# Kernel tuning notes

Measured on AMD Instinct MI355X. Metric: run time of the kernel, lower is better.

The kernel has to match this reference:

```python
import math, functools
import jax, jax.numpy as jnp
from jax import lax

D_MODEL = 2048
BATCH = 4
SEQ = 4096
DEPTH = 2
DEC_BATCH = 16
DEC_SEQ = 16
PAST_LEN = 2048

CHUNK = 64
N_BRANCH = 3
BRANCH_WIDTH = 1024
POOL_WIDTH = BRANCH_WIDTH
POOL_WINDOWS = (2, 4, 8, 16)
POOL_GROUPS = len(POOL_WINDOWS)
POOL_GROUP_DIM = POOL_WIDTH // POOL_GROUPS
POOL_HIST = max(POOL_WINDOWS) - 1
RWKV_WIDTH = BRANCH_WIDTH
RWKV_HEAD = 64
RWKV_HEADS = RWKV_WIDTH // RWKV_HEAD
DECAY_RANK = 64
ICLR_RANK = 64
SHIFT_WIDTH = 3 * RWKV_WIDTH + DECAY_RANK + ICLR_RANK
GN_EPS = 64e-5
ATT_HEADS = 16
ATT_KV_HEADS = 4
ATT_GROUP = ATT_HEADS // ATT_KV_HEADS
ATT_HEAD_DIM = 64
ATT_WIDTH = ATT_HEADS * ATT_HEAD_DIM
KV_WIDTH = ATT_KV_HEADS * ATT_HEAD_DIM
WINDOW = 128
BAND_CHUNKS = WINDOW // CHUNK
BAND_KEYS = (BAND_CHUNKS + 1) * CHUNK
ATT_SCALE = ATT_HEAD_DIM ** -0.5
N_BUCKETS = 32
MAX_DISTANCE = 128
NEG_INF = -1e30
RMS_EPS = 1e-6
OFF_POOL = 0
OFF_SHIFT = OFF_POOL + POOL_WIDTH
OFF_Q = OFF_SHIFT + SHIFT_WIDTH
OFF_K = OFF_Q + ATT_WIDTH
OFF_V = OFF_K + KV_WIDTH
OFF_GATE = OFF_V + KV_WIDTH
OFF_MERGE = OFF_GATE + N_BRANCH * BRANCH_WIDTH
IN_WIDTH = OFF_MERGE + N_BRANCH * D_MODEL


def rms_norm(x, g):
    xf = x.astype(jnp.float32)
    y = xf * lax.rsqrt(jnp.mean(xf * xf, axis=-1, keepdims=True) + RMS_EPS)
    return (y * g.astype(jnp.float32)).astype(x.dtype)


def t5_bucket(rel):
    half = N_BUCKETS // 2
    n = -rel
    ret = jnp.where(n < 0, half, 0)
    n = jnp.abs(n)
    max_exact = half // 2
    large = max_exact + (jnp.log(jnp.maximum(n, 1).astype(jnp.float32) / max_exact)
                         / math.log(MAX_DISTANCE / max_exact) * (half - max_exact)).astype(jnp.int32)
    large = jnp.minimum(large, half - 1)
    return ret + jnp.where(n < max_exact, n, large)


def rel_bias(table, rel):
    return jnp.transpose(table[t5_bucket(rel)], (2, 0, 1)).astype(jnp.float32)


def sink_softmax(logits, sink):
    sink = jnp.broadcast_to(sink.astype(jnp.float32), logits.shape[:-1] + (1,))
    return jax.nn.softmax(jnp.concatenate([logits, sink], axis=-1), axis=-1)[..., :-1]


def pool_mix(u, hist, pos0):
    T = u.shape[1]
    ext = jnp.concatenate([hist.astype(u.dtype), u], axis=1).astype(jnp.float32)
    cs = jnp.concatenate([jnp.zeros_like(ext[:, :1]), jnp.cumsum(ext, axis=1)], axis=1)
    end = cs[:, POOL_HIST + 1:]
    pos = pos0 + jnp.arange(T)
    outs = []
    for g, w in enumerate(POOL_WINDOWS):
        sl = slice(g * POOL_GROUP_DIM, (g + 1) * POOL_GROUP_DIM)
        s = end[..., sl] - cs[:, POOL_HIST + 1 - w:POOL_HIST + 1 - w + T, sl]
        cnt = jnp.minimum(w, pos + 1).astype(jnp.float32)[None, :, None]
        outs.append(s / cnt)
    return (jnp.concatenate(outs, axis=-1) - u.astype(jnp.float32)).astype(u.dtype)


def rwkv_scan(r, w, k, v, a, b, s0):
    def step(s, inp):
        r_t, w_t, k_t, v_t, a_t, b_t = inp
        sa = jnp.einsum('bhij,bhj->bhi', s, a_t)
        s = s * w_t[:, :, None, :] + sa[..., None] * b_t[:, :, None, :] + v_t[..., None] * k_t[:, :, None, :]
        return s, jnp.einsum('bhij,bhj->bhi', s, r_t)
    xs = tuple(jnp.moveaxis(z, 1, 0) for z in (r, w, k, v, a, b))
    s, ys = lax.scan(step, s0, xs)
    return jnp.moveaxis(ys, 0, 1), s


def rwkv_branch(p, prev_row, s0, mu, w0, w_up, a0, a_up, k_k, k_a, r_k, gn_w, gn_b):
    B, T, _ = p.shape
    W = RWKV_WIDTH
    prev = jnp.concatenate([prev_row[:, None, :].astype(p.dtype), p[:, :-1]], axis=1)
    xs = p + (prev - p) * mu
    r, k, v = xs[..., :W], xs[..., W:2 * W], xs[..., 2 * W:3 * W]
    wd, ad = xs[..., 3 * W:3 * W + DECAY_RANK], xs[..., 3 * W + DECAY_RANK:]
    w_log = -jax.nn.softplus(-(w0 + jnp.tanh(wd) @ w_up)) - 0.5
    decay = jnp.exp(-jnp.exp(w_log.astype(jnp.float32)))
    a = jax.nn.sigmoid(a0 + ad @ a_up)
    heads = lambda z: z.astype(jnp.float32).reshape(B, T, RWKV_HEADS, RWKV_HEAD)
    kk = heads(k * k_k)
    kk = kk / jnp.maximum(jnp.sqrt(jnp.sum(kk * kk, axis=-1, keepdims=True)), 1e-12)
    k = k * (1 + (a - 1) * k_a)
    rh, kh, vh, ah, wh = heads(r), heads(k), heads(v), heads(a), heads(decay)
    y, s = rwkv_scan(rh, wh, kh, vh, -kk, kk * ah, s0.astype(jnp.float32))
    mean = jnp.mean(y, axis=-1, keepdims=True)
    var = jnp.mean(jnp.square(y - mean), axis=-1, keepdims=True)
    y = ((y - mean) * lax.rsqrt(var + GN_EPS)).reshape(B, T, W) * gn_w.astype(jnp.float32) + gn_b.astype(jnp.float32)
    bonus = jnp.sum(rh * kh * r_k.astype(jnp.float32).reshape(RWKV_HEADS, RWKV_HEAD), axis=-1, keepdims=True) * vh
    y = y + bonus.reshape(B, T, W)
    return y.astype(p.dtype), s


def swa_prompt(q, k, v, sink, bias):
    B, T = q.shape[:2]
    nc = T // CHUNK
    qb = q.reshape(B, nc, CHUNK, ATT_KV_HEADS, ATT_GROUP, ATT_HEAD_DIM)

    def band(z):
        zb = z.reshape(B, nc, CHUNK, ATT_KV_HEADS, ATT_HEAD_DIM)
        zp = jnp.pad(zb, ((0, 0), (BAND_CHUNKS, 0), (0, 0), (0, 0), (0, 0)))
        return jnp.concatenate([zp[:, i:i + nc] for i in range(BAND_CHUNKS + 1)], axis=2)

    kb, vb = band(k), band(v)
    logits = jnp.einsum('bnqkgd,bnskd->bnkgqs', qb, kb).astype(jnp.float32) * ATT_SCALE
    logits = logits + bias.reshape(ATT_KV_HEADS, ATT_GROUP, CHUNK, BAND_KEYS)
    key_chunk = jnp.arange(nc)[:, None] - BAND_CHUNKS + jnp.arange(BAND_KEYS)[None, :] // CHUNK
    logits = jnp.where((key_chunk >= 0)[None, :, None, None, None, :], logits, NEG_INF)
    probs = sink_softmax(logits, sink.reshape(ATT_KV_HEADS, ATT_GROUP)[:, :, None, None])
    out = jnp.einsum('bnkgqs,bnskd->bnqkgd', probs.astype(vb.dtype), vb)
    return out.reshape(B, T, ATT_WIDTH)


def swa_sample(q, k, v, k_cache, v_cache, sink, bias):
    B, T = q.shape[:2]
    kk = jnp.concatenate([k_cache.astype(k.dtype), k], axis=1)
    vv = jnp.concatenate([v_cache.astype(v.dtype), v], axis=1)
    S = kk.shape[1]
    qh = q.reshape(B, T, ATT_KV_HEADS, ATT_GROUP, ATT_HEAD_DIM)
    logits = jnp.einsum('btkgd,bskd->bkgts', qh, kk).astype(jnp.float32) * ATT_SCALE
    logits = logits + bias.reshape(ATT_KV_HEADS, ATT_GROUP, T, S)
    probs = sink_softmax(logits, sink.reshape(ATT_KV_HEADS, ATT_GROUP)[:, :, None, None])
    out = jnp.einsum('bkgts,bskd->btkgd', probs.astype(vv.dtype), vv)
    return out.reshape(B, T, ATT_WIDTH)


def mixer_layer(x, pos0, pool_hist, shift_prev, s0, attn_fn, norm_g, w_in, pool_w, pool_scale, mu, w0, w_up,
                a0, a_up, k_k, k_a, r_k, gn_w, gn_b, w_branch, w_out):
    B, T, _ = x.shape
    h = rms_norm(x, norm_g)
    proj = h @ w_in
    u_pool = proj[..., OFF_POOL:OFF_SHIFT]
    p_shift = proj[..., OFF_SHIFT:OFF_Q]
    q = proj[..., OFF_Q:OFF_K].reshape(B, T, ATT_HEADS, ATT_HEAD_DIM)
    k = proj[..., OFF_K:OFF_V].reshape(B, T, ATT_KV_HEADS, ATT_HEAD_DIM)
    v = proj[..., OFF_V:OFF_GATE].reshape(B, T, ATT_KV_HEADS, ATT_HEAD_DIM)
    zg = jax.nn.silu(proj[..., OFF_GATE:OFF_MERGE]).reshape(B, T, N_BRANCH, BRANCH_WIDTH)
    mg = jax.nn.sigmoid(proj[..., OFF_MERGE:]).reshape(B, T, N_BRANCH, D_MODEL)
    pooled = pool_mix(u_pool, pool_hist, pos0).reshape(B, T, POOL_GROUPS, POOL_GROUP_DIM)
    o_a = jnp.einsum('btgc,gcd->btgd', pooled, pool_w).reshape(B, T, POOL_WIDTH) * pool_scale
    o_b, s_new = rwkv_branch(p_shift, shift_prev, s0, mu, w0, w_up, a0, a_up, k_k, k_a, r_k, gn_w, gn_b)
    o_c = attn_fn(q, k, v).astype(x.dtype)
    merged = (mg[:, :, 0] * ((o_a * zg[:, :, 0]) @ w_branch[0])
              + mg[:, :, 1] * ((o_b * zg[:, :, 1]) @ w_branch[1])
              + mg[:, :, 2] * ((o_c * zg[:, :, 2]) @ w_branch[2]))
    y = x + merged @ w_out
    new_pool = jnp.concatenate([pool_hist.astype(u_pool.dtype), u_pool], axis=1)[:, -POOL_HIST:]
    return y, k, v, s_new, p_shift[:, -1], new_pool


def setup_inputs(seed: int = 0) -> dict:
    key = jax.random.key(seed)
    ks = jax.random.split(key, 26)
    f32 = jnp.float32
    nrm = lambda kk, shape, s: s * jax.random.normal(kk, shape, f32)
    n_cache = min(WINDOW, PAST_LEN)
    return {
        'x_prompt': nrm(ks[0], (BATCH, SEQ, D_MODEL), 1.0),
        'x_sample': nrm(ks[1], (DEC_BATCH, DEC_SEQ, D_MODEL), 1.0),
        'cache_attn_k': nrm(ks[2], (DEPTH, DEC_BATCH, n_cache, ATT_KV_HEADS, ATT_HEAD_DIM), 1.0),
        'cache_attn_v': nrm(ks[3], (DEPTH, DEC_BATCH, n_cache, ATT_KV_HEADS, ATT_HEAD_DIM), 1.0),
        'state_rwkv': nrm(ks[4], (DEPTH, DEC_BATCH, RWKV_HEADS, RWKV_HEAD, RWKV_HEAD), 0.3),
        'state_rwkv_shift': nrm(ks[5], (DEPTH, DEC_BATCH, SHIFT_WIDTH), 1.0),
        'state_pool': nrm(ks[6], (DEPTH, DEC_BATCH, POOL_HIST, POOL_WIDTH), 1.0),
        'norm_g': 1.0 + nrm(ks[7], (DEPTH, D_MODEL), 0.05),
        'w_in': nrm(ks[8], (DEPTH, D_MODEL, IN_WIDTH), D_MODEL ** -0.5),
        'pool_w': nrm(ks[9], (DEPTH, POOL_GROUPS, POOL_GROUP_DIM, POOL_GROUP_DIM), POOL_GROUP_DIM ** -0.5),
        'pool_scale': 1.0 + nrm(ks[10], (DEPTH, POOL_WIDTH), 0.1),
        'rwkv_mu': jax.random.uniform(ks[11], (DEPTH, SHIFT_WIDTH), f32),
        'rwkv_w0': jax.random.uniform(ks[12], (DEPTH, RWKV_WIDTH), f32, -6.0, 1.0),
        'rwkv_w_up': nrm(ks[13], (DEPTH, DECAY_RANK, RWKV_WIDTH), 0.5 * DECAY_RANK ** -0.5),
        'rwkv_a0': nrm(ks[14], (DEPTH, RWKV_WIDTH), 0.1),
        'rwkv_a_up': nrm(ks[15], (DEPTH, ICLR_RANK, RWKV_WIDTH), 0.5 * ICLR_RANK ** -0.5),
        'rwkv_k_k': 0.85 + nrm(ks[16], (DEPTH, RWKV_WIDTH), 0.05),
        'rwkv_k_a': 1.0 + nrm(ks[17], (DEPTH, RWKV_WIDTH), 0.05),
        'rwkv_r_k': nrm(ks[18], (DEPTH, RWKV_WIDTH), 0.1),
        'rwkv_gn_w': 1.0 + nrm(ks[19], (DEPTH, RWKV_WIDTH), 0.05),
        'rwkv_gn_b': nrm(ks[20], (DEPTH, RWKV_WIDTH), 0.02),
# ... rest of the reference not shown
```

## Files before the change

kernel.hip:

```cpp
#include <hip/hip_runtime.h>
#include <hip/hip_cooperative_groups.h>
#include <cstdio>
#include <type_traits>
namespace cg = cooperative_groups;

#define LAS __attribute__((address_space(3)))
typedef unsigned short u16;
typedef short bf16x8 __attribute__((ext_vector_type(8)));
typedef float f32x4 __attribute__((ext_vector_type(4)));
typedef float f32x16 __attribute__((ext_vector_type(16)));
typedef unsigned u32x4 __attribute__((ext_vector_type(4)));
typedef unsigned u32x2 __attribute__((ext_vector_type(2)));

constexpr int D = 2048, MP = 16384, MS = 256, M = MP + MS;
constexpr int NIN = 14976, NIN_PAD = 15104;
constexpr int OFF_POOL = 0, OFF_SHIFT = 1024, OFF_Q = 4224, OFF_K = 5248, OFF_V = 5504, OFF_GATE = 5760, OFF_MERGE = 8832;
constexpr int SHIFT_W = 3200;
constexpr size_t O_YP = 0, O_YS = O_YP + (size_t)MP * D, O_KP = O_YS + (size_t)MS * D, O_VP = O_KP + 2 * 4 * 128 * 256, O_KS = O_VP + 2 * 4 * 128 * 256,
                 O_VS = O_KS + 2 * 16 * 16 * 256, O_RP = O_VS + 2 * 16 * 16 * 256, O_RS = O_RP + 2 * 4 * 16 * 4096, O_SHP = O_RS + 2 * 16 * 16 * 4096,
                 O_SHS = O_SHP + 2 * 4 * 3200, O_PLP = O_SHS + 2 * 16 * 3200, O_PLS = O_PLP + 2 * 4 * 15 * 1024, O_END = O_PLS + 2 * 16 * 15 * 1024;
constexpr size_t WS_CTL = 0, WS_WTIN = 4096, WS_WTBR = WS_WTIN + (size_t)2 * NIN_PAD * 2048 * 2, WS_WTOUT = WS_WTBR + (size_t)2 * 3 * 2048 * 1024 * 2,
                 WS_WTPOOL = WS_WTOUT + (size_t)2 * 2048 * 2048 * 2, WS_WUPT = WS_WTPOOL + (size_t)2 * 4 * 256 * 256 * 2, WS_AUPT = WS_WUPT + (size_t)2 * 1024 * 64 * 2,
                 WS_H = WS_AUPT + (size_t)2 * 1024 * 64 * 2, WS_PROJ = WS_H + (size_t)M * 2048 * 2, WS_DEC = WS_PROJ + (size_t)M * NIN * 2,
                 WS_AA = WS_DEC + (size_t)M * 1024 * 4, WS_YRAW = WS_AA + (size_t)M * 1024 * 4, WS_END = WS_YRAW + (size_t)M * 1024 * 4;
constexpr int LDS_BYTES = 131072 + 512;

struct Params { const float* in[26]; float* out; unsigned char* ws; };

__device__ __forceinline__ unsigned pk_bf16(float lo, float hi) { unsigned r; asm("v_cvt_pk_bf16_f32 %0, %1, %2" : "=v"(r) : "v"(lo), "v"(hi)); return r; }
__device__ __forceinline__ u16 f2bf(float x) { return (u16)(pk_bf16(x, 0.f) & 0xffffu); }
__device__ __forceinline__ float bf2f(u16 x) { return __uint_as_float(((unsigned)x) << 16); }
__device__ __forceinline__ float lo_bf(unsigned w) { return __uint_as_float(w << 16); }
__device__ __forceinline__ float hi_bf(unsigned w) { return __uint_as_float(w & 0xffff0000u); }
__device__ __forceinline__ float sigm(float x) { return __builtin_amdgcn_rcpf(1.f + __expf(-x)); }
__device__ __forceinline__ int opaque_tid() {
    extern __shared__ __attribute__((aligned(16))) unsigned char smem_all[];
    const int key = __builtin_amdgcn_s_getreg(10244) & 63;
    int wv = ((const volatile int*)(smem_all + 131072 + 256))[key];
    wv = __builtin_amdgcn_readfirstlane(wv);
    int t = (wv << 6) | (int)__builtin_amdgcn_mbcnt_hi(~0u, __builtin_amdgcn_mbcnt_lo(~0u, 0u));
    asm volatile("" : "+v"(t)); return t; }
template <int CTRL> __device__ __forceinline__ float dppf(float x) { return __int_as_float(__builtin_amdgcn_update_dpp(0, __float_as_int(x), CTRL, 0xF, 0xF, true)); }
__device__ __forceinline__ float wave_sum(float x) {
    x += dppf<0xB1>(x); x += dppf<0x4E>(x); x += dppf<0x141>(x); x += dppf<0x140>(x);
    x += __int_as_float(__builtin_amdgcn_update_dpp(0, __float_as_int(x), 0x142, 0xA, 0xF, false));
    x += __int_as_float(__builtin_amdgcn_update_dpp(0, __float_as_int(x), 0x143, 0xC, 0xF, false));
    return __int_as_float(__builtin_amdgcn_readlane(__float_as_int(x), 63));
}
__device__ __forceinline__ float red8(float x) { x += dppf<0xB1>(x); x += dppf<0x4E>(x); x += dppf<0x141>(x); return x; }
__device__ __forceinline__ void unpack8(u32x4 w, float* f) {
    f[0] = lo_bf(w.x); f[1] = hi_bf(w.x); f[2] = lo_bf(w.y); f[3] = hi_bf(w.y); f[4] = lo_bf(w.z); f[5] = hi_bf(w.z); f[6] = lo_bf(w.w); f[7] = hi_bf(w.w);
}

__device__ __forceinline__ void tr_cvt(const float* __restrict__ src, int K, int N, u16* __restrict__ dst, int& base, float* tile) {
    const int tid = opaque_tid();
    const int tn = N >> 7, tk = K >> 6, nt = tn * tk;
    const int G = gridDim.x;
    const int start = (int)((blockIdx.x + G - (base % G)) % G);
    for (int t = start; t < nt; t += G) {
        const int k0 = (t / tn) << 6, n0 = (t % tn) << 7;
        __syncthreads();
        {
            const int r = tid >> 5, c = (tid & 31) << 2;
            f32x4 v[4];
#pragma unroll
            for (int q = 0; q < 4; ++q) v[q] = *(const f32x4*)(src + (size_t)(k0 + r + q * 16) * N + n0 + c);
#pragma unroll
            for (int q = 0; q < 4; ++q)
#pragma unroll
                for (int e = 0; e < 4; ++e) tile[(r + q * 16) * 129 + c + e] = v[q][e];
        }
        __syncthreads();
        {
            const int n = tid >> 2, k16 = (tid & 3) << 4;
            float v[16];
#pragma unroll
            for (int e = 0; e < 16; ++e) v[e] = tile[(k16 + e) * 129 + n];
            u32x4 w0, w1;
            w0.x = pk_bf16(v[0], v[1]); w0.y = pk_bf16(v[2], v[3]); w0.z = pk_bf16(v[4], v[5]); w0.w = pk_bf16(v[6], v[7]);
            w1.x = pk_bf16(v[8], v[9]); w1.y = pk_bf16(v[10], v[11]); w1.z = pk_bf16(v[12], v[13]); w1.w = pk_bf16(v[14], v[15]);
            u16* dp = dst + (size_t)(n0 + n) * K + k0 + k16;
            *(u32x4*)dp = w0; *(u32x4*)(dp + 8) = w1;
        }
    }
    base += nt;
}

template <bool TO_BF16>
__device__ __forceinline__ void rms_rows(const float* xp, const float* xs, const float* __restrict__ g, u16* h, float* yo) {
    const int tid_ = opaque_tid(); const int wid = tid_ >> 6, lane = tid_ & 63;
    const int stride = gridDim.x * 8;
    for (int row0 = blockIdx.x * 8 + wid; row0 < M; row0 += 2 * stride) {
        const int rowB = row0 + stride; const bool hasB = rowB < M;
        const float* srcA = row0 < MP ? xp + (size_t)row0 * D : xs + (size_t)(row0 - MP) * D;
        const float* srcB = hasB ? (rowB < MP ? xp + (size_t)rowB * D : xs + (size_t)(rowB - MP) * D) : srcA;
        f32x4 va[8], vb[8]; float sa = 0.f, sb = 0.f;
#pragma unroll
        for (int i = 0; i < 8; ++i) { va[i] = *(const f32x4*)(srcA + i * 256 + lane * 4); vb[i] = *(const f32x4*)(srcB + i * 256 + lane * 4); }
#pragma unroll
        for (int i = 0; i < 8; ++i) { sa += va[i][0] * va[i][0] + va[i][1] * va[i][1] + va[i][2] * va[i][2] + va[i][3] * va[i][3];
                                      sb += vb[i][0] * vb[i][0] + vb[i][1] * vb[i][1] + vb[i][2] * vb[i][2] + vb[i][3] * vb[i][3]; }
        sa = wave_sum(sa); sb = wave_sum(sb);
        const float ra = rsqrtf(sa * (1.0f / D) + 1e-6f), rb = rsqrtf(sb * (1.0f / D) + 1e-6f);
#pragma unroll
        for (int i = 0; i < 8; ++i) {
            const f32x4 gg = *(const f32x4*)(g + i * 256 + lane * 4);
            f32x4 oa, ob;
#pragma unroll
            for (int e = 0; e < 4; ++e) { oa[e] = va[i][e] * ra * gg[e]; ob[e] = vb[i][e] * rb * gg[e]; }
            if (TO_BF16) {
                u32x2 w; w.x = pk_bf16(oa[0], oa[1]); w.y = pk_bf16(oa[2], oa[3]); *(u32x2*)(h + (size_t)row0 * D + i * 256 + lane * 4) = w;
                if (hasB) { w.x = pk_bf16(ob[0], ob[1]); w.y = pk_bf16(ob[2], ob[3]); *(u32x2*)(h + (size_t)rowB * D + i * 256 + lane * 4) = w; }
            } else {
                *(f32x4*)(yo + (size_t)row0 * D + i * 256 + lane * 4) = oa;
                if (hasB) *(f32x4*)(yo + (size_t)rowB * D + i * 256 + lane * 4) = ob;
            }
        }
    }
}

constexpr int BM = 256, BK = 64, HALF = 128, HTB = HALF * BK * 2;
__device__ __forceinline__ int lds_byte(int r, int c) { const int st = (r >> 4) * 2 + (c >> 5), rr = r & 15, cc = c & 31, ob = rr * 64 + cc * 2; return st * 1024 + (ob ^ (((ob >> 9) & 1) << 5)); }
__device__ __forceinline__ void stage_rc(int b, int& R, int& C) { const int st = b / 1024, sb = b % 1024, swz = sb ^ (((sb >> 9) & 1) << 5); R = (st >> 1) * 16 + swz / 64; C = (st & 1) * 32 + (swz % 64) / 2; }
__device__ __forceinline__ int perm32(int rho) { const int n = rho >> 4, i = rho & 15; return 8 * (i >> 2) + 4 * n + (i & 3); }
struct Unit { int pm, pn, z; };

template <class Epi, class Sched>
__device__ __forceinline__ void gemm_phase(LAS unsigned char* lds, const int K, const int lda, Sched& S, const Epi& E) {
    const int tid = opaque_tid(), wid = __builtin_amdgcn_readfirstlane(tid >> 6), lane = tid & 63, wr = wid >> 2, wc = wid & 3, fr = lane & 15, fq = lane >> 4;
    const int nt = K / BK;
    unsigned voffA[2], voffB[2];
#pragma unroll
    for (int i = 0; i < 2; ++i) { int R, C; stage_rc(tid * 16 + i * 8192, R, C); const int Rb = (R & ~31) + perm32(R & 31);
        voffA[i] = (unsigned)(R * lda + C) * 2u; voffB[i] = (unsigned)(Rb * K + C) * 2u; }
    const size_t kstep = (size_t)(BK * 2);
    const size_t hstepA = (size_t)HALF * lda * 2, hstepB = (size_t)HALF * K * 2;
    const unsigned ldsw = (unsigned)wid * 1024u;
    const int aoff = lds_byte(wr * 64 + fr, fq * 8), boff = lds_byte(wc * 32 + fr, fq * 8);
#define PG8_SA(b, h) (((b) * 2 + (h)) * HTB)
#define PG8_SB(b, h) ((4 + (b) * 2 + (h)) * HTB)
#define PG8_STAGE(bufoff, gbase, voff) do { _Pragma("unroll") for (int _i = 0; _i < 2; ++_i) \
        __builtin_amdgcn_global_load_lds((const unsigned*)((const char*)(gbase) + (voff)[_i]), (LAS unsigned*)(lds + (bufoff) + ldsw + _i * 8192), 16, 0, 0); } while (0)
#define PG8_LDA(dst, b, h) do { _Pragma("unroll") for (int m = 0; m < 4; ++m) _Pragma("unroll") for (int k = 0; k < 2; ++k) dst[m][k] = *(const LAS bf16x8*)(lds + PG8_SA(b, h) + aoff + m * 2048 + k * 1024); } while (0)
#define PG8_LDB(dst, b, h) do { _Pragma("unroll") for (int n = 0; n < 2; ++n) _Pragma("unroll") for (int k = 0; k < 2; ++k) dst[n][k] = *(const LAS bf16x8*)(lds + PG8_SB(b, h) + boff + n * 2048 + k * 1024); } while (0)
#define PG8_MMA(ai, bj, At, Bt) do { __builtin_amdgcn_s_setprio(1); _Pragma("unroll") for (int m = 0; m < 4; ++m) _Pragma("unroll") for (int n = 0; n < 2; ++n) _Pragma("unroll") for (int k = 0; k < 2; ++k) \
        acc[ai][bj][m][n] = __builtin_amdgcn_mfma_f32_16x16x32_bf16(Bt[n][k], At[m][k], acc[ai][bj][m][n], 0, 0, 0); __builtin_amdgcn_s_setprio(0); } while (0)
#define PG8_WAIT_V(n) asm volatile("s_waitcnt vmcnt(" #n ")" ::: "memory")
#define PG8_WAIT_L(n) asm volatile("s_waitcnt lgkmcnt(" #n ")" ::: "memory")
#define PG8_BAR __builtin_amdgcn_s_barrier()
#define PG8_SCHED __builtin_amdgcn_sched_barrier(0)
    Unit cur, nxt; int ui = 0;
    if (!S.next(0, cur)) return;
    f32x4 acc[2][2][4][2];
#pragma unroll
    for (int a = 0; a < 2; ++a)
#pragma unroll
        for (int b = 0; b < 2; ++b)
#pragma unroll
            for (int m = 0; m < 4; ++m)
#pragma unroll
                for (int n = 0; n < 2; ++n) acc[a][b][m][n] = (f32x4){0.f, 0.f, 0.f, 0.f};
    bf16x8 At[4][2], B0[2][2], B1[2][2];
    const char* cA = S.aptr(cur); const char* cB = S.bptr(cur);
    PG8_STAGE(PG8_SB(0, 0), cB, voffB); PG8_STAGE(PG8_SA(0, 0), cA, voffA); PG8_STAGE(PG8_SB(0, 1), cB + hstepB, voffB); PG8_STAGE(PG8_SA(0, 1), cA + hstepA, voffA);
    if (wr == 1) PG8_BAR;
    PG8_WAIT_V(4); PG8_BAR;
    PG8_STAGE(PG8_SB(1, 0), cB + kstep, voffB); PG8_STAGE(PG8_SA(1, 0), cA + kstep, voffA); PG8_STAGE(PG8_SB(1, 1), cB + hstepB + kstep, voffB);
    PG8_WAIT_V(6); PG8_BAR;
    for (;;) {
        const bool has_next = S.next(ui + 1, nxt);
        const char* nA = has_next ? S.aptr(nxt) : cA; const char* nB = has_next ? S.bptr(nxt) : cB;
        for (int t = 0; t < nt; t += 2) {
            const bool last = (t == nt - 2);
            const char* a1 = cA + (size_t)(t + 1) * kstep;
// ... 614 lines not shown
#pragma unroll
        for (int mb = 0; mb < 4; ++mb) {
            const int R = tile * 128 + mrow0 + mb * 16 + fr;
            u16* gp = proj + (size_t)R * NIN + OFF_GATE + colg;
            const u32x2 gz = *(const u32x2*)gp;
            u32x2 o;
            o.x = pk_bf16(acc[nb][mb][0] * sc[0] * lo_bf(gz.x), acc[nb][mb][1] * sc[1] * hi_bf(gz.x));
            o.y = pk_bf16(acc[nb][mb][2] * sc[2] * lo_bf(gz.y), acc[nb][mb][3] * sc[3] * hi_bf(gz.y));
            *(u32x2*)gp = o;
        }
    }
}

__device__ __forceinline__ int t5_bucket_n(int n) {
    const int ret = n < 0 ? 16 : 0;
    n = n < 0 ? -n : n;
    int v;
    if (n < 8) v = n; else if (n < 12) v = 8; else if (n < 16) v = 9; else if (n < 23) v = 10; else if (n < 32) v = 11;
    else if (n < 46) v = 12; else if (n < 64) v = 13; else if (n < 91) v = 14; else v = 15;
    return ret + v;
}
__device__ __forceinline__ void attn_item(const Params& P, int l, int item, unsigned char* smem) {
    const int tid = opaque_tid(), w = tid >> 6, lane = tid & 63, lq = lane & 31, hh = lane >> 5;
    u16* Ks = (u16*)smem;
    u16* Vt = Ks + 192 * 72;
    float* biasT = (float*)(Vt + 64 * 200);
    u16* proj = (u16*)(P.ws + WS_PROJ);
    const bool samp = item >= 1024;
    int b, nc = 0, kh;
    if (!samp) { b = item >> 8; nc = (item >> 2) & 63; kh = item & 3; } else { const int it = item - 1024; b = it >> 2; kh = it & 3; }
    const size_t qrow0 = samp ? (size_t)MP + (size_t)b * 16 : (size_t)b * 4096 + (size_t)nc * 64;
    __syncthreads();
    for (int idx = tid; idx < 1536; idx += 512) {
        const int s = idx >> 3, d0 = (idx & 7) * 8;
        float kf[8], vf[8];
        bool valid = true, fromproj = true; size_t row = 0;
        if (!samp) { const int tk = nc * 64 - 128 + s; if (tk < 0) valid = false; else row = (size_t)b * 4096 + tk; }
        else { if (s < 128) fromproj = false; else if (s < 144) row = (size_t)MP + (size_t)b * 16 + (s - 128); else valid = false; }
        if (!valid) {
#pragma unroll
            for (int e = 0; e < 8; ++e) { kf[e] = 0.f; vf[e] = 0.f; }
        } else if (fromproj) {
            unpack8(*(const u32x4*)(proj + row * NIN + OFF_K + kh * 64 + d0), kf);
            unpack8(*(const u32x4*)(proj + row * NIN + OFF_V + kh * 64 + d0), vf);
        } else {
            const size_t o = (((size_t)(l * 16 + b) * 128 + s) * 4 + kh) * 64 + d0;
            const f32x4 k0 = *(const f32x4*)(P.in[2] + o), k1 = *(const f32x4*)(P.in[2] + o + 4);
            const f32x4 v0 = *(const f32x4*)(P.in[3] + o), v1 = *(const f32x4*)(P.in[3] + o + 4);
#pragma unroll
            for (int e = 0; e < 4; ++e) { kf[e] = k0[e]; kf[4 + e] = k1[e]; vf[e] = v0[e]; vf[4 + e] = v1[e]; }
        }
        u32x4 kw; kw.x = pk_bf16(kf[0], kf[1]); kw.y = pk_bf16(kf[2], kf[3]); kw.z = pk_bf16(kf[4], kf[5]); kw.w = pk_bf16(kf[6], kf[7]);
        *(u32x4*)(Ks + s * 72 + d0) = kw;
#pragma unroll
        for (int e = 0; e < 8; ++e) Vt[(d0 + e) * 200 + s] = f2bf(vf[e]);
    }
    for (int idx = tid; idx < 1024; idx += 512) {
        const int g = idx >> 8, x = idx & 255;
        biasT[idx] = P.in[22][t5_bucket_n(x - 63) * 16 + kh * 4 + g];
    }
    __syncthreads();
    const int nrows = samp ? 64 : 256;
    if (w * 32 < nrows) {
        const int r = w * 32 + lq;
        int g, t;
        if (!samp) { g = r >> 6; t = r & 63; } else { g = r >> 4; t = r & 15; }
        const int head = kh * 4 + g;
        const size_t qrow = qrow0 + t;
        bf16x8 qf[4];
#pragma unroll
        for (int ks = 0; ks < 4; ++ks) qf[ks] = *(const bf16x8*)(proj + qrow * NIN + OFF_Q + head * 64 + ks * 16 + hh * 8);
        const int kb_lo = samp ? 0 : (nc >= 2 ? 0 : (2 - nc) * 2);
        const int kb_hi = samp ? 5 : 6;
        f32x16 sc[6];
#pragma unroll
        for (int kb = 0; kb < 6; ++kb) {
#pragma unroll
            for (int j = 0; j < 16; ++j) sc[kb][j] = 0.f;
            if (kb >= kb_lo && kb < kb_hi) {
#pragma unroll
                for (int ks = 0; ks < 4; ++ks) {
                    const bf16x8 kf = *(const bf16x8*)(Ks + (kb * 32 + lq) * 72 + ks * 16 + hh * 8);
                    sc[kb] = __builtin_amdgcn_mfma_f32_32x32x16_bf16(kf, qf[ks], sc[kb], 0, 0, 0);
                }
            }
        }
        const float sink = P.in[21][l * 16 + head];
        const float* bt = biasT + g * 256 + 63 + t + 128;
        float mx = sink;
#pragma unroll
        for (int kb = 0; kb < 6; ++kb) {
            if (kb >= kb_lo && kb < kb_hi) {
#pragma unroll
                for (int j = 0; j < 16; ++j) {
                    const int key = kb * 32 + 8 * (j >> 2) + 4 * hh + (j & 3);
                    float lg = sc[kb][j] * 0.125f + bt[-key];
                    if (samp && key >= 144) lg = -1e30f;
                    sc[kb][j] = lg; mx = fmaxf(mx, lg);
                }
            }
        }
        mx = fmaxf(mx, __shfl_xor(mx, 32));
        float sum = 0.f;
#pragma unroll
        for (int kb = 0; kb < 6; ++kb) {
            if (kb >= kb_lo && kb < kb_hi) {
#pragma unroll
                for (int j = 0; j < 16; ++j) { const float p = __expf(sc[kb][j] - mx); sc[kb][j] = p; sum += p; }
            }
        }
        sum += __shfl_xor(sum, 32);
        sum += __expf(sink - mx);
        const float inv = 1.f / sum;
        f32x16 oacc[2];
#pragma unroll
        for (int db = 0; db < 2; ++db)
#pragma unroll
            for (int j = 0; j < 16; ++j) oacc[db][j] = 0.f;
#pragma unroll
        for (int kb = 0; kb < 6; ++kb) {
            if (kb >= kb_lo && kb < kb_hi) {
#pragma unroll
                for (int k2 = 0; k2 < 2; ++k2) {
                    u32x4 pw;
                    pw.x = pk_bf16(sc[kb][8 * k2 + 0], sc[kb][8 * k2 + 1]); pw.y = pk_bf16(sc[kb][8 * k2 + 2], sc[kb][8 * k2 + 3]);
                    pw.z = pk_bf16(sc[kb][8 * k2 + 4], sc[kb][8 * k2 + 5]); pw.w = pk_bf16(sc[kb][8 * k2 + 6], sc[kb][8 * k2 + 7]);
                    bf16x8 pf; __builtin_memcpy(&pf, &pw, 16);
#pragma unroll
                    for (int db = 0; db < 2; ++db) {
                        const u16* vp = Vt + (db * 32 + lq) * 200 + kb * 32 + 16 * k2 + 4 * hh;
                        u32x4 vw; const u32x2 va = *(const u32x2*)vp, vb2 = *(const u32x2*)(vp + 8);
                        vw.x = va.x; vw.y = va.y; vw.z = vb2.x; vw.w = vb2.y;
                        bf16x8 vfr; __builtin_memcpy(&vfr, &vw, 16);
                        oacc[db] = __builtin_amdgcn_mfma_f32_32x32x16_bf16(vfr, pf, oacc[db], 0, 0, 0);
                    }
                }
            }
        }
#pragma unroll
        for (int db = 0; db < 2; ++db)
#pragma unroll
            for (int jq = 0; jq < 4; ++jq) {
                const int d = db * 32 + 8 * jq + 4 * hh;
                u16* gp = proj + qrow * NIN + OFF_GATE + 2048 + head * 64 + d;
                const u32x2 gz = *(const u32x2*)gp;
                u32x2 o;
                o.x = pk_bf16(oacc[db][4 * jq + 0] * inv * lo_bf(gz.x), oacc[db][4 * jq + 1] * inv * hi_bf(gz.x));
                o.y = pk_bf16(oacc[db][4 * jq + 2] * inv * lo_bf(gz.y), oacc[db][4 * jq + 3] * inv * hi_bf(gz.y));
                *(u32x2*)gp = o;
            }
    }
}

template <int l>
__device__ __forceinline__ void layer_body(const Params& P, cg::grid_group& grid, unsigned char* smem) {
    const int G = gridDim.x, bid = blockIdx.x;
    unsigned* ctl = (unsigned*)(P.ws + WS_CTL);
    u16* wtin = (u16*)(P.ws + WS_WTIN); u16* wtbr = (u16*)(P.ws + WS_WTBR); u16* wtout = (u16*)(P.ws + WS_WTOUT);
    u16* hbuf = (u16*)(P.ws + WS_H); u16* proj = (u16*)(P.ws + WS_PROJ);
    LAS unsigned char* lds = (LAS unsigned char*)smem;
    LAS int* slot = (LAS int*)(lds + 131072);
        const u16* wt_l = wtin + (size_t)l * NIN_PAD * 2048;
        EpiIn ein{proj};
        { SchedIn S{hbuf, wt_l, 0, nullptr, slot, G, bid, 0, opaque_tid() == 0}; gemm_phase(lds, 2048, 2048, S, ein); }
        grid.sync();
        for (int t = bid; t < MP / 64; t += G) rwkv_prep_tile<4>(P, l, t * 64, smem);
        for (int t = bid; t < MS / 16; t += G) rwkv_prep_tile<1>(P, l, MP + t * 16, smem);
        grid.sync();
        if (G > 128) {
            if (bid < 64) scan_item(P, l, bid, smem, 0, 192);
            else { SchedIn S{hbuf, wt_l, 1, nullptr, slot, G - 64, bid - 64, 0, false}; gemm_phase(lds, 2048, 2048, S, ein); }
            grid.sync();
            if (bid < 64) scan_item(P, l, bid, smem, 192, 256, true);
            else {
                for (int v = bid; v < 320; v += G - 64) scan_item(P, l, v, smem);
                side_outputs(P, l, G - 64, bid - 64);
                for (int it = bid - 64; it < 1088 + 520; it += G - 64) { if (it < 1088) attn_item(P, l, it, smem); else pool_item(P, l, it - 1088, smem); }
            }
            grid.sync();
            { const int per = (M + G - 1) / G, rb = bid * per; rwkv_post_rows(P, l, rb, (rb + per) < M ? (rb + per) : M); }
        } else {
            for (int v = bid; v < 320; v += G) scan_item(P, l, v, smem);
            __syncthreads();
            { SchedIn S{hbuf, wt_l, 1, ctl + l * 16, slot, G, bid, 0, opaque_tid() == 0}; gemm_phase(lds, 2048, 2048, S, ein); }
            grid.sync();
            side_outputs(P, l, G, bid);
            for (int it = bid; it < 1088 + 520 + 520; it += G) {
                if (it < 1088) attn_item(P, l, it, smem);
                else if (it < 1608) pool_item(P, l, it - 1088, smem);
                else rwkv_post_rows(P, l, (it - 1608) * 32, (it - 1608) * 32 + 32);
            }
        }
        grid.sync();
        { SchedBr S{proj, wtbr + (size_t)l * 3 * 2048 * 1024, G, bid}; EpiBr e{proj, hbuf}; __syncthreads(); gemm_phase(lds, 1024, NIN, S, e); }
        for (int t = bid; t < 256; t += G) branch_small(P, l, t, smem);
        grid.sync();
        { SchedOut S{hbuf, wtout + (size_t)l * 2048 * 2048, G, bid};
          EpiOut e{l == 0 ? P.in[0] : P.out, l == 0 ? P.in[1] : P.out + (size_t)MP * D, P.out}; gemm_phase(lds, 2048, 2048, S, e); }
        for (int t = bid; t < 256; t += G) out_small(P, l, t, smem);
        grid.sync();
        if (l == 0) { rms_rows<true>(P.out, P.out + (size_t)MP * D, P.in[7] + D, hbuf, nullptr); grid.sync(); }
    }

__global__ void __launch_bounds__(512, 2) fwd_megakernel(Params P) {
    extern __shared__ __attribute__((aligned(16))) unsigned char smem[];
    cg::grid_group grid = cg::this_grid();
    const int G = gridDim.x, bid = blockIdx.x;
    unsigned* ctl = (unsigned*)(P.ws + WS_CTL);
    u16* wtin = (u16*)(P.ws + WS_WTIN); u16* wtbr = (u16*)(P.ws + WS_WTBR); u16* wtout = (u16*)(P.ws + WS_WTOUT);
    u16* wtpool = (u16*)(P.ws + WS_WTPOOL); u16* wupt = (u16*)(P.ws + WS_WUPT); u16* aupt = (u16*)(P.ws + WS_AUPT);
    u16* hbuf = (u16*)(P.ws + WS_H); u16* proj = (u16*)(P.ws + WS_PROJ);
    LAS unsigned char* lds = (LAS unsigned char*)smem;
    LAS int* slot = (LAS int*)(lds + 131072);

    if ((threadIdx.x & 63) == 0) ((volatile int*)(smem + 131072 + 256))[__builtin_amdgcn_s_getreg(10244) & 63] = threadIdx.x >> 6;
    __syncthreads();
    if (bid == 0 && opaque_tid() < 64) ctl[opaque_tid()] = 0u;
    {
        int base = 0; float* tile = (float*)smem;
        for (int l = 0; l < 2; ++l) {
            tr_cvt(P.in[8] + (size_t)l * 2048 * NIN, 2048, NIN, wtin + (size_t)l * NIN_PAD * 2048, base, tile);
            for (int b = 0; b < 3; ++b) tr_cvt(P.in[23] + (size_t)(l * 3 + b) * 1024 * 2048, 1024, 2048, wtbr + (size_t)(l * 3 + b) * 2048 * 1024, base, tile);
            tr_cvt(P.in[24] + (size_t)l * 2048 * 2048, 2048, 2048, wtout + (size_t)l * 2048 * 2048, base, tile);
            for (int g = 0; g < 4; ++g) tr_cvt(P.in[9] + (size_t)(l * 4 + g) * 65536, 256, 256, wtpool + (size_t)(l * 4 + g) * 65536, base, tile);
            tr_cvt(P.in[13] + (size_t)l * 64 * 1024, 64, 1024, wupt + (size_t)l * 1024 * 64, base, tile);
            tr_cvt(P.in[15] + (size_t)l * 64 * 1024, 64, 1024, aupt + (size_t)l * 1024 * 64, base, tile);
        }
    }
    rms_rows<true>(P.in[0], P.in[1], P.in[7], hbuf, nullptr);
    grid.sync();

    layer_body<0>(P, grid, smem);
    layer_body<1>(P, grid, smem);
    rms_rows<false>(P.out, P.out + (size_t)MP * D, P.in[25], nullptr, P.out);
}

extern "C" void kernel_launch(void* const* d_in, const int* in_sizes, int n_in, void* d_out, int out_size, void* d_ws, size_t ws_size, hipStream_t stream) {
    static int grid_blocks = 0;
    if (grid_blocks == 0) {
        if (n_in != 26 || (size_t)out_size != O_END || ws_size < WS_END) {
            fprintf(stderr, "kernel_launch: unexpected shapes: n_in %d out %d ws %zu (need %zu)\n", n_in, out_size, ws_size, (size_t)WS_END); grid_blocks = -1; return; }
        int dev = 0, cus = 0, per_cu = 0;
        hipGetDevice(&dev);
        hipDeviceGetAttribute(&cus, hipDeviceAttributeMultiprocessorCount, dev);
        hipFuncSetAttribute((const void*)fwd_megakernel, hipFuncAttributeMaxDynamicSharedMemorySize, LDS_BYTES);
        hipOccupancyMaxActiveBlocksPerMultiprocessor(&per_cu, (const void*)fwd_megakernel, 512, LDS_BYTES);
        if (per_cu < 1) per_cu = 1;
        grid_blocks = cus * per_cu;
        if (grid_blocks > 256) grid_blocks = 256;
    }
    if (grid_blocks < 0) return;
    Params p{};
    for (int i = 0; i < 26; ++i) p.in[i] = (const float*)d_in[i];
    p.out = (float*)d_out; p.ws = (unsigned char*)d_ws;
    void* args[] = {&p};
    hipError_t e = hipLaunchCooperativeKernel((const void*)fwd_megakernel, dim3(grid_blocks), dim3(512), args, LDS_BYTES, stream);
    if (e != hipSuccess) fprintf(stderr, "cooperative launch failed: %s (grid %d)\n", hipGetErrorString(e), grid_blocks);
}
```

Before: 4.355 ms.

## Replace cooperative grid.sync with hierarchical per-XCD atomic barrier

Swaps the cooperative-groups grid barrier inside the layer bodies for a custom two-level barrier. Blocks first arrive on a counter for their own XCD, and one representative per XCD then syncs on a top-level counter. The goal is to cut cross-die atomic traffic and barrier latency across the many phase boundaries. In exchange it adds a host memset before each launch, timeout escape logic that could silently break synchronisation, and subtle memory-ordering risk.

```diff
diff --git a/kernel.hip b/kernel.hip
--- a/kernel.hip
+++ b/kernel.hip
@@ -19,7 +19,7 @@
 constexpr size_t O_YP = 0, O_YS = O_YP + (size_t)MP * D, O_KP = O_YS + (size_t)MS * D, O_VP = O_KP + 2 * 4 * 128 * 256, O_KS = O_VP + 2 * 4 * 128 * 256,
                  O_VS = O_KS + 2 * 16 * 16 * 256, O_RP = O_VS + 2 * 16 * 16 * 256, O_RS = O_RP + 2 * 4 * 16 * 4096, O_SHP = O_RS + 2 * 16 * 16 * 4096,
                  O_SHS = O_SHP + 2 * 4 * 3200, O_PLP = O_SHS + 2 * 16 * 3200, O_PLS = O_PLP + 2 * 4 * 15 * 1024, O_END = O_PLS + 2 * 16 * 15 * 1024;
-constexpr size_t WS_CTL = 0, WS_WTIN = 4096, WS_WTBR = WS_WTIN + (size_t)2 * NIN_PAD * 2048 * 2, WS_WTOUT = WS_WTBR + (size_t)2 * 3 * 2048 * 1024 * 2,
+constexpr size_t WS_BAR = 0, WS_CTL = 16384, WS_WTIN = 20480, WS_WTBR = WS_WTIN + (size_t)2 * NIN_PAD * 2048 * 2, WS_WTOUT = WS_WTBR + (size_t)2 * 3 * 2048 * 1024 * 2,
                  WS_WTPOOL = WS_WTOUT + (size_t)2 * 2048 * 2048 * 2, WS_WUPT = WS_WTPOOL + (size_t)2 * 4 * 256 * 256 * 2, WS_AUPT = WS_WUPT + (size_t)2 * 1024 * 64 * 2,
                  WS_H = WS_AUPT + (size_t)2 * 1024 * 64 * 2, WS_PROJ = WS_H + (size_t)M * 2048 * 2, WS_DEC = WS_PROJ + (size_t)M * NIN * 2,
                  WS_AA = WS_DEC + (size_t)M * 1024 * 4, WS_YRAW = WS_AA + (size_t)M * 1024 * 4, WS_END = WS_YRAW + (size_t)M * 1024 * 4;
@@ -940,8 +940,69 @@
     }
 }
 
+#define XB_TMO      128
+#define XB_XCNT(j)  (256  + 64 * (j))
+#define XB_XSUB(j)  (1280 + 64 * (j))
+#define XB_XGEN(j)  (2304 + 64 * (j))
+#define XB_TOP      3328
+#define XB_TOPGEN   3392
+#define XCD_BAR_WORDS 3456
+#define XB_SPIN_CAP (1u << 20)
+__device__ __forceinline__ unsigned xb_ld(unsigned* p)              { return __hip_atomic_load(p, __ATOMIC_RELAXED, __HIP_MEMORY_SCOPE_AGENT); }
+__device__ __forceinline__ unsigned xb_add(unsigned* p, unsigned v) { return __hip_atomic_fetch_add(p, v, __ATOMIC_RELAXED, __HIP_MEMORY_SCOPE_AGENT); }
+__device__ __forceinline__ unsigned xb_xcc_id() { return (unsigned)__builtin_amdgcn_s_getreg((3 << 11) | 20) & 0xFu; }
+#define XB_SPIN(cond, bar) do { unsigned _sp = 0; while (cond) { __builtin_amdgcn_s_sleep(1); \
+    if ((++_sp & 255u) == 0u) { if (xb_ld(&(bar)[XB_TMO])) break; if (_sp > XB_SPIN_CAP) { atomicAdd(&(bar)[XB_TMO], 1u); break; } } } } while (0)
+struct XcdBarrier { unsigned* bar; unsigned x; volatile LAS unsigned* st; };
+__device__ __forceinline__ XcdBarrier xcd_barrier_post(unsigned* bar, volatile LAS unsigned* st) {
+    XcdBarrier b; b.bar = bar; b.x = xb_xcc_id(); b.st = st;
+    if (opaque_tid() == 0) (void)xb_add(&bar[XB_XCNT(b.x)], 1u);
+    return b;
+}
+__device__ __forceinline__ void xcd_barrier_complete(unsigned* bar, unsigned x, unsigned& nloc, unsigned& nx) {
+    const unsigned G = gridDim.x;
+    unsigned sum, cnt, mine, sp = 0u;
+    for (;;) {
+        sum = 0u; cnt = 0u; mine = 0u;
+#pragma unroll
+        for (unsigned j = 0; j < 16; ++j) { const unsigned c = xb_ld(&bar[XB_XCNT(j)]); sum += c; cnt += (c > 0u) ? 1u : 0u; mine = (j == x) ? c : mine; }
+        if (sum == G) break;
+        __builtin_amdgcn_s_sleep(1);
+        if ((++sp & 255u) == 0u) { if (xb_ld(&bar[XB_TMO])) break; if (sp > XB_SPIN_CAP) { atomicAdd(&bar[XB_TMO], 1u); break; } }
+    }
+    nloc = mine > 0u ? mine : 1u; nx = cnt > 0u ? cnt : 1u;
+}
+__device__ __forceinline__ void xcd_barrier(const XcdBarrier& b) {
+    asm volatile("s_waitcnt vmcnt(0)" ::: "memory");
+    __syncthreads();
+    if (opaque_tid() == 0) {
+        unsigned* bar = b.bar;
+        __builtin_amdgcn_s_waitcnt(0);
+        unsigned nloc = b.st[0], nx = b.st[1];
+        if (nloc == 0u) { xcd_barrier_complete(bar, b.x, nloc, nx); b.st[0] = nloc; b.st[1] = nx; }
+        const unsigned old = xb_add(&bar[XB_XSUB(b.x)], 1u);
+        const unsigned gen = old / nloc;
+        if (old + 1u == (gen + 1u) * nloc) {
+            __builtin_amdgcn_fence(__ATOMIC_RELEASE, "agent");
+            asm volatile("s_waitcnt vmcnt(0)" ::: "memory");
+            const unsigned og = xb_add(&bar[XB_TOP], 1u);
+            const unsigned tg = og / nx;
+            if (og + 1u == (tg + 1u) * nx) xb_add(&bar[XB_TOPGEN], 1u);
+            else XB_SPIN(xb_ld(&bar[XB_TOPGEN]) == tg, bar);
+            __builtin_amdgcn_fence(__ATOMIC_ACQUIRE, "agent");
+            xb_add(&bar[XB_XGEN(b.x)], 1u);
+            asm volatile("s_waitcnt vmcnt(0)" ::: "memory");
+        } else {
+            XB_SPIN(xb_ld(&bar[XB_XGEN(b.x)]) == gen, bar);
+            __builtin_amdgcn_fence(__ATOMIC_ACQUIRE, "agent");
+            asm volatile("s_waitcnt vmcnt(0)" ::: "memory");
+        }
+    }
+    __syncthreads();
+}
+
 template <int l>
-__device__ __forceinline__ void layer_body(const Params& P, cg::grid_group& grid, unsigned char* smem) {
+__device__ __forceinline__ void layer_body(const Params& P, const XcdBarrier& xb, unsigned char* smem) {
     const int G = gridDim.x, bid = blockIdx.x;
     unsigned* ctl = (unsigned*)(P.ws + WS_CTL);
     u16* wtin = (u16*)(P.ws + WS_WTIN); u16* wtbr = (u16*)(P.ws + WS_WTBR); u16* wtout = (u16*)(P.ws + WS_WTOUT);
@@ -951,27 +1012,27 @@
         const u16* wt_l = wtin + (size_t)l * NIN_PAD * 2048;
         EpiIn ein{proj};
         { SchedIn S{hbuf, wt_l, 0, nullptr, slot, G, bid, 0, opaque_tid() == 0}; gemm_phase(lds, 2048, 2048, S, ein); }
-        grid.sync();
+        xcd_barrier(xb);
         for (int t = bid; t < MP / 64; t += G) rwkv_prep_tile<4>(P, l, t * 64, smem);
         for (int t = bid; t < MS / 16; t += G) rwkv_prep_tile<1>(P, l, MP + t * 16, smem);
-        grid.sync();
+        xcd_barrier(xb);
         if (G > 128) {
             if (bid < 64) scan_item(P, l, bid, smem, 0, 192);
             else { SchedIn S{hbuf, wt_l, 1, nullptr, slot, G - 64, bid - 64, 0, false}; gemm_phase(lds, 2048, 2048, S, ein); }
-            grid.sync();
+            xcd_barrier(xb);
             if (bid < 64) scan_item(P, l, bid, smem, 192, 256, true);
             else {
                 for (int v = bid; v < 320; v += G - 64) scan_item(P, l, v, smem);
                 side_outputs(P, l, G - 64, bid - 64);
                 for (int it = bid - 64; it < 1088 + 520; it += G - 64) { if (it < 1088) attn_item(P, l, it, smem); else pool_item(P, l, it - 1088, smem); }
             }
-            grid.sync();
+            xcd_barrier(xb);
             { const int per = (M + G - 1) / G, rb = bid * per; rwkv_post_rows(P, l, rb, (rb + per) < M ? (rb + per) : M); }
         } else {
             for (int v = bid; v < 320; v += G) scan_item(P, l, v, smem);
             __syncthreads();
             { SchedIn S{hbuf, wt_l, 1, ctl + l * 16, slot, G, bid, 0, opaque_tid() == 0}; gemm_phase(lds, 2048, 2048, S, ein); }
-            grid.sync();
+            xcd_barrier(xb);
             side_outputs(P, l, G, bid);
             for (int it = bid; it < 1088 + 520 + 520; it += G) {
                 if (it < 1088) attn_item(P, l, it, smem);
@@ -979,15 +1040,15 @@
                 else rwkv_post_rows(P, l, (it - 1608) * 32, (it - 1608) * 32 + 32);
             }
         }
-        grid.sync();
+        xcd_barrier(xb);
         { SchedBr S{proj, wtbr + (size_t)l * 3 * 2048 * 1024, G, bid}; EpiBr e{proj, hbuf}; __syncthreads(); gemm_phase(lds, 1024, NIN, S, e); }
         for (int t = bid; t < 256; t += G) branch_small(P, l, t, smem);
-        grid.sync();
+        xcd_barrier(xb);
         { SchedOut S{hbuf, wtout + (size_t)l * 2048 * 2048, G, bid};
           EpiOut e{l == 0 ? P.in[0] : P.out, l == 0 ? P.in[1] : P.out + (size_t)MP * D, P.out}; gemm_phase(lds, 2048, 2048, S, e); }
         for (int t = bid; t < 256; t += G) out_small(P, l, t, smem);
-        grid.sync();
-        if (l == 0) { rms_rows<true>(P.out, P.out + (size_t)MP * D, P.in[7] + D, hbuf, nullptr); grid.sync(); }
+        xcd_barrier(xb);
+        if (l == 0) { rms_rows<true>(P.out, P.out + (size_t)MP * D, P.in[7] + D, hbuf, nullptr); xcd_barrier(xb); }
     }
 
 __global__ void __launch_bounds__(512, 2) fwd_megakernel(Params P) {
@@ -1002,7 +1063,9 @@
     LAS int* slot = (LAS int*)(lds + 131072);
 
     if ((threadIdx.x & 63) == 0) ((volatile int*)(smem + 131072 + 256))[__builtin_amdgcn_s_getreg(10244) & 63] = threadIdx.x >> 6;
+    if (threadIdx.x < 4) ((volatile unsigned*)(smem + 131072 + 64))[threadIdx.x] = 0u;
     __syncthreads();
+    const XcdBarrier xb = xcd_barrier_post((unsigned*)(P.ws + WS_BAR), (volatile LAS unsigned*)(lds + 131072 + 64));
     if (bid == 0 && opaque_tid() < 64) ctl[opaque_tid()] = 0u;
     {
         int base = 0; float* tile = (float*)smem;
@@ -1018,8 +1081,8 @@
     rms_rows<true>(P.in[0], P.in[1], P.in[7], hbuf, nullptr);
     grid.sync();
 
-    layer_body<0>(P, grid, smem);
-    layer_body<1>(P, grid, smem);
+    layer_body<0>(P, xb, smem);
+    layer_body<1>(P, xb, smem);
     rms_rows<false>(P.out, P.out + (size_t)MP * D, P.in[25], nullptr, P.out);
 }
 
@@ -1041,6 +1104,7 @@
     Params p{};
     for (int i = 0; i < 26; ++i) p.in[i] = (const float*)d_in[i];
     p.out = (float*)d_out; p.ws = (unsigned char*)d_ws;
+    (void)hipMemsetAsync((char*)d_ws + WS_BAR, 0, 16384, stream);
     void* args[] = {&p};
     hipError_t e = hipLaunchCooperativeKernel((const void*)fwd_megakernel, dim3(grid_blocks), dim3(512), args, LDS_BYTES, stream);
     if (e != hipSuccess) fprintf(stderr, "cooperative launch failed: %s (grid %d)\n", hipGetErrorString(e), grid_blocks);
```

New measurement: 4.171 ms. -4.2%, faster.
